# Kernel tuning notes

Measured on AMD Instinct MI355X. Metric: run time of the kernel, lower is better.

## Reference

```python
import math
import jax, jax.numpy as jnp
from jax import lax

D_MODEL = 1024
BATCH = 1
SEQ = 16384
DEPTH = 2

GRID_W = 64
CTX_LEN = 256
HEAD_DIM = 64
ROPE_THETA = 10000.0
ROPE_FREQS = HEAD_DIM // 4
Q_BLOCK = 128
RMS_EPS = 1e-6

CONV_W = D_MODEL // 2
GQA_HEADS = 8
KV_HEADS = 2
GQA_W = GQA_HEADS * HEAD_DIM
KV_W = KV_HEADS * HEAD_DIM
EV_IN = 3 * CONV_W + GQA_W + 2 * KV_W
EV_SPLITS = [CONV_W, 2 * CONV_W, 3 * CONV_W, 3 * CONV_W + GQA_W, 3 * CONV_W + GQA_W + KV_W]
EV_KV_OFF = 3 * CONV_W + GQA_W
EV_OUT = CONV_W + GQA_W

S5_W = D_MODEL // 2
S5_GROUP_CH = 16
S5_GROUPS = S5_W // S5_GROUP_CH
S5_STATE = 64
S5_DT_MIN = 1e-3
S5_DT_MAX = 1e-1
DIFF_HEADS = 4
DIFF_W = DIFF_HEADS * 2 * HEAD_DIM
OD_IN = S5_W + 3 * DIFF_W
OD_SPLITS = [S5_W, S5_W + DIFF_W, S5_W + 2 * DIFF_W]
OD_K_OFF = S5_W + DIFF_W
OD_OUT = S5_W + DIFF_W

D_FF = 2816

N_EVEN = (DEPTH + 1) // 2
N_ODD = DEPTH // 2
F32 = jnp.float32


def rmsnorm(x, g, eps=RMS_EPS):
    xf = x.astype(F32)
    y = xf * lax.rsqrt(jnp.mean(xf * xf, axis=-1, keepdims=True) + eps)
    return (y * g.astype(F32)).astype(x.dtype)


def modulate(x, g, shift, scale):
    return rmsnorm(x, g) * (1 + scale) + shift


def dwconv3(x, w):
    xp = jnp.pad(x, ((0, 0), (1, 1), (0, 0)))
    return xp[:, :-2] * w[0] + xp[:, 1:-1] * w[1] + xp[:, 2:] * w[2]


def rope_tables(rows):
    row = jnp.repeat(jnp.arange(rows, dtype=F32), GRID_W)
    col = jnp.tile(jnp.arange(GRID_W, dtype=F32), rows)
    inv = ROPE_THETA ** (-jnp.arange(ROPE_FREQS, dtype=F32) / ROPE_FREQS)
    ang = jnp.concatenate([row[:, None] * inv, col[:, None] * inv], axis=-1)
    return jnp.cos(ang), jnp.sin(ang)


def apply_rope(x, cos, sin):
    half = x.shape[-1] // 2
    bshape = (1, x.shape[1]) + (1,) * (x.ndim - 3) + (half,)
    cs = cos.reshape(bshape)
    sn = sin.reshape(bshape)
    xf = x.astype(F32).reshape(x.shape[:-1] + (half, 2))
    xe, xo = xf[..., 0], xf[..., 1]
    out = jnp.stack([xe * cs - xo * sn, xe * sn + xo * cs], axis=-1)
    return out.reshape(x.shape).astype(x.dtype)


def _blocks(x):
    b, l = x.shape[:2]
    return jnp.moveaxis(x.reshape((b, l // Q_BLOCK, Q_BLOCK) + x.shape[2:]), 1, 0)


def _unblocks(y):
    nb, b, qb = y.shape[:3]
    return jnp.moveaxis(y, 0, 1).reshape((b, nb * qb) + y.shape[3:])


def gqa_attention(q, k, v):
    b, l, h, d = q.shape
    kvh = k.shape[2]
    qg = q.reshape(b, l, kvh, h // kvh, d)
    scale = d ** -0.5

    def one_block(qb):
        s = jnp.einsum('bqkgd,bskd->bkgqs', qb, k).astype(F32) * scale
        p = jax.nn.softmax(s, axis=-1).astype(v.dtype)
        return jnp.einsum('bkgqs,bskd->bqkgd', p, v)

    o = _unblocks(lax.map(one_block, _blocks(qg)))
    return o.reshape(b, l, h * d)


def diff_attention(q, k, v, lam):
    scale = q.shape[-1] ** -0.5

    def one_block(qb):
        s = jnp.einsum('bqhcd,bshcd->bhcqs', qb, k).astype(F32) * scale
        p = jax.nn.softmax(s, axis=-1)
        a = (p[:, :, 0] - lam * p[:, :, 1]).astype(v.dtype)
        return jnp.einsum('bhqs,bshe->bqhe', a, v)

    return _unblocks(lax.map(one_block, _blocks(q)))


def s5_discretise(a_re, a_im, log_dt, b_re, b_im):
    dt = jnp.exp(log_dt)[:, None]
    mag = jnp.exp(a_re * dt)
    ab_re = mag * jnp.cos(a_im * dt)
    ab_im = mag * jnp.sin(a_im * dt)
    nr, ni = ab_re - 1.0, ab_im
    den = a_re * a_re + a_im * a_im
    cr = ((nr * a_re + ni * a_im) / den)[..., None]
    ci = ((ni * a_re - nr * a_im) / den)[..., None]
    bb_re = cr * b_re - ci * b_im
    bb_im = cr * b_im + ci * b_re
    return ab_re, ab_im, bb_re, bb_im


def _complex_affine_combine(e1, e2):
    a1r, a1i, b1r, b1i = e1
    a2r, a2i, b2r, b2i = e2
    return (a2r * a1r - a2i * a1i,
            a2r * a1i + a2i * a1r,
            a2r * b1r - a2i * b1i + b2r,
            a2r * b1i + a2i * b1r + b2i)


def s5_scan(bu_re, bu_im, ab_re, ab_im, h0, reverse):
    if h0 is not None:
        h0r, h0i = h0
        edge = -1 if reverse else 0
        bu_re = bu_re.at[:, edge].add(ab_re * h0r - ab_im * h0i)
        bu_im = bu_im.at[:, edge].add(ab_re * h0i + ab_im * h0r)
    a_re = jnp.broadcast_to(ab_re, bu_re.shape)
    a_im = jnp.broadcast_to(ab_im, bu_im.shape)
    _, _, hr, hi = lax.associative_scan(_complex_affine_combine, (a_re, a_im, bu_re, bu_im),
                                        reverse=reverse, axis=1)
    return hr, hi


def s5_input(ug, bb_re, bb_im):
    return (jnp.einsum('blgh,gph->blgp', ug, bb_re), jnp.einsum('blgh,gph->blgp', ug, bb_im))


def s5_readout(hr, hi, c_re, c_im):
    b, l, g, _ = hr.shape
    y = jnp.einsum('gcp,blgp->blgc', c_re, hr) - jnp.einsum('gcp,blgp->blgc', c_im, hi)
    return y.reshape(b, l, g * c_re.shape[1])


def s5_glu(y, u, d_skip, glu_w):
    z = jax.nn.gelu(y + d_skip.astype(F32) * u.astype(F32)).astype(u.dtype)
    val, gate = jnp.split(z @ glu_w, 2, axis=-1)
    return val * jax.nn.sigmoid(gate)


def s5_bidirectional(u, uc, a_re, a_im, log_dt, b_re, b_im, c_re, c_im, d_skip, glu_w, ctx_out):
    b, l, _ = u.shape
    ug = u.astype(F32).reshape(b, l, S5_GROUPS, S5_GROUP_CH)
    ucg = uc.astype(F32).reshape(b, uc.shape[1], S5_GROUPS, S5_GROUP_CH)
    ys, ycs = [], []
    for direction in range(2):
        rev = direction == 1
        ab_re, ab_im, bb_re, bb_im = s5_discretise(
            a_re[direction].astype(F32), a_im[direction].astype(F32), log_dt[direction].astype(F32),
            b_re[direction].astype(F32), b_im[direction].astype(F32))
        cr, ci = c_re[direction].astype(F32), c_im[direction].astype(F32)
        hcr, hci = s5_scan(*s5_input(ucg, bb_re, bb_im), ab_re, ab_im, None, rev)
        edge = 0 if rev else -1
        hr, hi = s5_scan(*s5_input(ug, bb_re, bb_im), ab_re, ab_im, (hcr[:, edge], hci[:, edge]), rev)
        ys.append(s5_readout(hr, hi, cr, ci))
        if ctx_out:
            ycs.append(s5_readout(hcr, hci, cr, ci))
    y = s5_glu(ys[0] + ys[1], u, d_skip, glu_w)
    yc = s5_glu(ycs[0] + ycs[1], uc, d_skip, glu_w) if ctx_out else None
    return y, yc


def conv_ffn(h, w_up, conv_w, conv_b, w_down):
    u = dwconv3(h @ w_up, conv_w) + conv_b
    a, g = jnp.split(u, 2, axis=-1)
    return (a * jax.nn.silu(g)) @ w_down


def mixer_conv_gqa(h, hc, w_in, conv_w, q_g, k_g, w_out, cos, sin, ctx_out):
    b, l, _ = h.shape
    cl = hc.shape[1]
    gb, gc, hv, q, k, v = jnp.split(h @ w_in, EV_SPLITS, axis=-1)
    y_conv = gb * dwconv3(gc * hv, conv_w)
    q = apply_rope(rmsnorm(q.reshape(b, l, GQA_HEADS, HEAD_DIM), q_g), cos, sin)
    k = apply_rope(rmsnorm(k.reshape(b, l, KV_HEADS, HEAD_DIM), k_g), cos, sin)
    v = v.reshape(b, l, KV_HEADS, HEAD_DIM)
    if ctx_out:
        cgb, cgc, chv, cq, ck, cv = jnp.split(hc @ w_in, EV_SPLITS, axis=-1)
    else:
        ck, cv = jnp.split(hc @ w_in[:, EV_KV_OFF:], [KV_W], axis=-1)
    kc = rmsnorm(ck.reshape(b, cl, KV_HEADS, HEAD_DIM), k_g)
    vc = cv.reshape(b, cl, KV_HEADS, HEAD_DIM)
    y_att = gqa_attention(q, jnp.concatenate([kc, k], axis=1), jnp.concatenate([vc, v], axis=1))
    y = jnp.concatenate([y_conv, y_att], axis=-1) @ w_out
    if not ctx_out:
        return y, None
    yc_conv = cgb * dwconv3(cgc * chv, conv_w)
    qc = rmsnorm(cq.reshape(b, cl, GQA_HEADS, HEAD_DIM), q_g)
    yc_att = gqa_attention(qc, kc, vc)
    yc = jnp.concatenate([yc_conv, yc_att], axis=-1) @ w_out
    return y, yc


def mixer_s5_diff(h, hc, w_in, a_re, a_im, log_dt, b_re, b_im, c_re, c_im, d_skip, glu_w,
                  lam_q1, lam_k1, lam_q2, lam_k2, subln_g, w_out, cos, sin, lam_init, ctx_out):
    b, l, _ = h.shape
    cl = hc.shape[1]
    u, q, k, v = jnp.split(h @ w_in, OD_SPLITS, axis=-1)
    if ctx_out:
        uc, qc, kc, vc = jnp.split(hc @ w_in, OD_SPLITS, axis=-1)
    else:
        uc = hc @ w_in[:, :S5_W]
        kc, vc = jnp.split(hc @ w_in[:, OD_K_OFF:], 2, axis=-1)
    y_s5, yc_s5 = s5_bidirectional(u, uc, a_re, a_im, log_dt, b_re, b_im, c_re, c_im, d_skip, glu_w, ctx_out)

    lam = (jnp.exp(jnp.sum(lam_q1.astype(F32) * lam_k1.astype(F32)))
           - jnp.exp(jnp.sum(lam_q2.astype(F32) * lam_k2.astype(F32))) + lam_init)
    q = apply_rope(q.reshape(b, l, DIFF_HEADS, 2, HEAD_DIM), cos, sin)
    k = apply_rope(k.reshape(b, l, DIFF_HEADS, 2, HEAD_DIM), cos, sin)
    v = v.reshape(b, l, DIFF_HEADS, 2 * HEAD_DIM)
    kc = kc.reshape(b, cl, DIFF_HEADS, 2, HEAD_DIM)
    vc = vc.reshape(b, cl, DIFF_HEADS, 2 * HEAD_DIM)
    o = diff_attention(q, jnp.concatenate([kc, k], axis=1), jnp.concatenate([vc, v], axis=1), lam)
    y_att = (rmsnorm(o, subln_g) * (1.0 - lam_init)).reshape(b, l, DIFF_W)
    y = jnp.concatenate([y_s5, y_att], axis=-1) @ w_out
    if not ctx_out:
        return y, None
    oc = diff_attention(qc.reshape(b, cl, DIFF_HEADS, 2, HEAD_DIM), kc, vc, lam)
    yc_att = (rmsnorm(oc, subln_g) * (1.0 - lam_init)).reshape(b, cl, DIFF_W)
    yc = jnp.concatenate([yc_s5, yc_att], axis=-1) @ w_out
    return y, yc


def setup_inputs(seed: int = 0) -> dict:
    key = jax.random.key(seed)
    ks = iter(jax.random.split(key, 40))

    def nrm(shape, std):
        return std * jax.random.normal(next(ks), shape, F32)

    def gain(shape):
        return 1.0 + nrm(shape, 0.02)

    d, ne, no = D_MODEL, N_EVEN, N_ODD
    p = {}
    p['x'] = nrm((BATCH, SEQ, d), 1.0)
    p['c'] = nrm((BATCH, d), 1.0)
    p['ctx'] = nrm((BATCH, CTX_LEN, d), 1.0)
# ... rest of the reference not shown
```

## Files before the change

### kernel.hip

```cpp
#include <hip/hip_runtime.h>
#include <hip/hip_cooperative_groups.h>
#include <stdint.h>
#include <stdio.h>
namespace cg = cooperative_groups;

#define DI __device__ __forceinline__
typedef unsigned short u16;
typedef short bf16x8 __attribute__((ext_vector_type(8)));
typedef float f32x16 __attribute__((ext_vector_type(16)));
typedef float f32x4 __attribute__((ext_vector_type(4)));
typedef __bf16 bf2_t __attribute__((ext_vector_type(2)));
typedef float f2_t __attribute__((ext_vector_type(2)));

constexpr int DM = 1024;
constexpr int LSEQ = 16384;
constexpr int CTXN = 256;
constexpr int MT = LSEQ + CTXN;
constexpr int DFF = 2816;
constexpr int NCHUNK = MT / 64;
constexpr int LDS_BYTES = 77824;
#ifndef REP_A
#define REP_A 1
#endif
#ifndef REP_G
#define REP_G 1
#endif
#ifndef REP_O
#define REP_O 1
#endif
#ifndef REP_P
#define REP_P 1
#endif
#ifndef REP_S
#define REP_S 1
#endif
constexpr float LOG2E = 1.4426950408889634f;

DI unsigned pk2(float a, float b) { f2_t v = {a, b}; bf2_t r = __builtin_convertvector(v, bf2_t); return __builtin_bit_cast(unsigned, r); }
DI u16 f2bf(float a) { return (u16)(pk2(a, 0.f) & 0xffffu); }
DI float bflo(unsigned v) { return __uint_as_float(v << 16); }
DI float bfhi(unsigned v) { return __uint_as_float(v & 0xffff0000u); }
DI float bf2f(u16 v) { return __uint_as_float(((unsigned)v) << 16); }
DI int crow(int i, int h) { return (i & 3) + 8 * (i >> 2) + 4 * h; }
DI float wsum(float v) {
  v += __shfl_xor(v, 32); v += __shfl_xor(v, 16); v += __shfl_xor(v, 8);
  v += __shfl_xor(v, 4); v += __shfl_xor(v, 2); v += __shfl_xor(v, 1); return v;
}
DI float hsum32(float v) {
  v += __shfl_xor(v, 16); v += __shfl_xor(v, 8); v += __shfl_xor(v, 4); v += __shfl_xor(v, 2); v += __shfl_xor(v, 1); return v;
}
DI float silu_f(float x) { return x / (1.f + __expf(-x)); }
DI float sigmoid_f(float x) { return 1.f / (1.f + __expf(-x)); }
DI float gelu_tanh(float x) {
  float a = 0.7978845608028654f * (x + 0.044715f * x * x * x);
  float t = 1.f - 2.f / (__expf(2.f * a) + 1.f);
  return 0.5f * x * (1.f + t);
}
// ... 25 lines not shown
    if (n < 512) return (n >> 5) * 64 + (n & 31);
    int m = n - 512; return (m >> 5) * 64 + 32 + (m & 31);
  }
  return n;
}

DI void transpose_tile(const float* __restrict__ W, int K, int N, u16* __restrict__ Wt, int kind, int tile, float* sm) {
  const int nN = N >> 6;
  const int k0 = (tile / nN) * 64, n0 = (tile % nN) * 64;
  const int tid = threadIdx.x;
  for (int r = tid >> 6; r < 64; r += 4) sm[r * 65 + (tid & 63)] = W[(size_t)(k0 + r) * N + n0 + (tid & 63)];
  __syncthreads();
  const int kk = (tid & 31) * 2;
  for (int n = tid >> 5; n < 64; n += 8) {
    unsigned v = pk2(sm[kk * 65 + n], sm[(kk + 1) * 65 + n]);
    *(unsigned*)(Wt + (size_t)perm_row(kind, n0 + n) * K + k0 + kk) = v;
  }
  __syncthreads();
}

DI void phase_prep_weights(const Params& p, char* smem) {
  float* sm = (float*)smem;
  const float* srcs[9] = {p.ev_w_in, p.ev_w_out, p.ffn_w_up, p.ffn_w_down, p.od_w_in, p.glu_w, p.od_w_out,
                          p.ffn_w_up + (size_t)DM * 2 * DFF, p.ffn_w_down + (size_t)DFF * DM};
  u16* dsts[9] = {p.wt_in0, p.wt_out0, p.wt_up0, p.wt_dn0, p.wt_in1, p.wt_glu, p.wt_out1, p.wt_up1, p.wt_dn1};
  const int Ks[9] = {1024, 1024, 1024, DFF, 1024, 512, 1024, 1024, DFF};
  const int Ns[9] = {2304, 1024, 2 * DFF, 1024, 2048, 1024, 1024, 2 * DFF, 1024};
  const int kinds[9] = {0, 0, 1, 0, 0, 2, 0, 1, 0};
  int total = 0;
#pragma unroll
  for (int i = 0; i < 9; ++i) total += (Ks[i] >> 6) * (Ns[i] >> 6);
// ... 75 lines not shown
      for (int j = 0; j < 4; ++j) ss += xv[j].x * xv[j].x + xv[j].y * xv[j].y + xv[j].z * xv[j].z + xv[j].w * xv[j].w;
      ss = wsum(ss);
      const float rinv = rsqrtf(ss * (1.f / DM) + 1e-6f);
      const float* sh = modh + (size_t)(isc ? 6 : 0) * DM + shift_idx * DM;
      const float* sc = sh + DM;
#pragma unroll
      for (int j = 0; j < 4; ++j) {
        float4 g = *(const float4*)(gpre + j * 256 + lane * 4);
        float4 s1 = *(const float4*)(sh + j * 256 + lane * 4);
        float4 s2 = *(const float4*)(sc + j * 256 + lane * 4);
        float h0 = xv[j].x * rinv * g.x * (1.f + s2.x) + s1.x;
        float h1 = xv[j].y * rinv * g.y * (1.f + s2.y) + s1.y;
        float h2 = xv[j].z * rinv * g.z * (1.f + s2.z) + s1.z;
        float h3 = xv[j].w * rinv * g.w * (1.f + s2.w) + s1.w;
        uint2 o; o.x = pk2(h0, h1); o.y = pk2(h2, h3);
        *(uint2*)(Hout + (size_t)row * DM + j * 256 + lane * 4) = o;
      }
    }
  }
}

enum { EPI_SPLIT = 0, EPI_F32 = 1, EPI_GLU = 2, EPI_FFNUP = 3 };
struct GemmDesc {
  const u16* A; const u16* Bt; int lda; int K; int nN; int tm0; int nM;
  void* d0; void* d1; int ld0; int ld1; int split;
  const float* cw; const float* cb;
  const u16* zrow;
};

template <int MODE>
DI void gemm_tile(const GemmDesc& g, char* smem, int tmi, int tn) {
  const int tid = threadIdx.x, lane = tid & 63, w = tid >> 6, h = lane >> 5, l31 = lane & 31;
  const int wm = w >> 1, wn = w & 1;
  constexpr int ASZ = 256 * 64, BSZ = 128 * 64, STG = ASZ + BSZ;
  int seq_base = 0, seq_len = MT, vrow0 = tmi * 256;
  if (MODE == EPI_FFNUP) {
    if (tmi < 2) { seq_base = 0; seq_len = CTXN; vrow0 = 254 * tmi - 1; }
    else { seq_base = CTXN; seq_len = LSEQ; vrow0 = 254 * (tmi - 2) - 1; }
  }
  const int gkc = ((tid & 3) ^ ((tid >> 4) & 3)) * 8;
  const u16* arow[4];
#pragma unroll
  for (int j = 0; j < 4; ++j) {
    const int r = (tid >> 2) + 64 * j;
    if (MODE == EPI_FFNUP) {
      const int v = vrow0 + r;
      arow[j] = (v >= 0 && v < seq_len) ? g.A + (size_t)(seq_base + v) * g.lda + gkc : g.zrow + gkc;
    } else {
      arow[j] = g.A + (size_t)(vrow0 + r) * g.lda + gkc;
    }
  }
  const u16* brow[2];
#pragma unroll
  for (int j = 0; j < 2; ++j) brow[j] = g.Bt + (size_t)(tn * 128 + (tid >> 2) + 64 * j) * g.K + gkc;
  f32x16 acc[4][2];
#pragma unroll
  for (int a = 0; a < 4; ++a)
#pragma unroll
    for (int b = 0; b < 2; ++b)
#pragma unroll
      for (int i = 0; i < 16; ++i) acc[a][b][i] = 0.f;

  const int nk = g.K >> 5;
  char* dma_dst = smem + (w * 64) * 16;
#define G_DMA(kt, stg) { char* d_ = dma_dst + (stg) * STG; \
    __builtin_amdgcn_global_load_lds((const unsigned*)(arow[0] + (kt) * 32), (unsigned*)(d_), 16, 0, 0); \
    __builtin_amdgcn_global_load_lds((const unsigned*)(arow[1] + (kt) * 32), (unsigned*)(d_ + 4096), 16, 0, 0); \
    __builtin_amdgcn_global_load_lds((const unsigned*)(arow[2] + (kt) * 32), (unsigned*)(d_ + 8192), 16, 0, 0); \
    __builtin_amdgcn_global_load_lds((const unsigned*)(arow[3] + (kt) * 32), (unsigned*)(d_ + 12288), 16, 0, 0); \
    __builtin_amdgcn_global_load_lds((const unsigned*)(brow[0] + (kt) * 32), (unsigned*)(d_ + ASZ), 16, 0, 0); \
    __builtin_amdgcn_global_load_lds((const unsigned*)(brow[1] + (kt) * 32), (unsigned*)(d_ + ASZ + 4096), 16, 0, 0); }
  const int sw = (l31 >> 2) & 3;
  const int aoff0 = (wm * 128 + l31) * 64 + ((h ^ sw) * 16);
  const int aoff1 = (wm * 128 + l31) * 64 + (((2 + h) ^ sw) * 16);
  const int boff0 = ASZ + (wn * 64 + l31) * 64 + ((h ^ sw) * 16);
  const int boff1 = ASZ + (wn * 64 + l31) * 64 + (((2 + h) ^ sw) * 16);
#define G_COMPUTE(stg) { const char* sb_ = smem + (stg) * STG; \
    _Pragma("unroll") for (int ks = 0; ks < 2; ++ks) { \
      bf16x8 af[4], bf[2]; \
      _Pragma("unroll") for (int mi = 0; mi < 4; ++mi) af[mi] = *(const bf16x8*)(sb_ + (ks ? aoff1 : aoff0) + mi * 32 * 64); \
      _Pragma("unroll") for (int ni = 0; ni < 2; ++ni) bf[ni] = *(const bf16x8*)(sb_ + (ks ? boff1 : boff0) + ni * 32 * 64); \
      _Pragma("unroll") for (int mi = 0; mi < 4; ++mi) \
        _Pragma("unroll") for (int ni = 0; ni < 2; ++ni) acc[mi][ni] = MFMA32(af[mi], bf[ni], acc[mi][ni]); \
    } }
#define RAW_BARRIER() { asm volatile("s_waitcnt lgkmcnt(0)" ::: "memory"); __builtin_amdgcn_s_barrier(); }
  G_DMA(0, 0);
  G_DMA(1, 1);
  int stg = 0;
  for (int kt = 0; kt < nk - 1; ++kt) {
    asm volatile("s_waitcnt vmcnt(6)" ::: "memory");
    RAW_BARRIER();
    if (kt + 2 < nk) { const int s2 = (stg == 0) ? 2 : stg - 1; G_DMA(kt + 2, s2); }
    G_COMPUTE(stg);
    stg = (stg == 2) ? 0 : stg + 1;
  }
  asm volatile("s_waitcnt vmcnt(0)" ::: "memory");
  RAW_BARRIER();
  G_COMPUTE(stg);
  __syncthreads();
  const int rbase = tmi * 256 + wm * 128;
  const int cbase = tn * 128 + wn * 64;
  char* wl = smem + w * 19456;
  if (MODE == EPI_F32) {
    float* dst = (float*)g.d0;
    float* lf = (float*)wl;
#pragma unroll
    for (int mi = 0; mi < 4; ++mi) {
#pragma unroll
      for (int ni = 0; ni < 2; ++ni)
#pragma unroll
        for (int i = 0; i < 16; ++i) lf[crow(i, h) * 68 + ni * 32 + l31] = acc[mi][ni][i];
#pragma unroll
      for (int it = 0; it < 8; ++it) {
        const int r = it * 4 + (lane >> 4), c4 = (lane & 15) * 4;
// ... 18 lines not shown
        *(uint4*)(dst + (size_t)(rbase + mi * 32 + r) * ld + cc + c8) = v;
      }
    }
  } else if (MODE == EPI_GLU) {
    u16* dst = (u16*)g.d0;
    const int col0 = (tn * 2 + wn) * 32;
    u16* lh = (u16*)wl;
#pragma unroll
    for (int mi = 0; mi < 4; ++mi) {
#pragma unroll
      for (int i = 0; i < 16; ++i) lh[crow(i, h) * 40 + l31] = f2bf(acc[mi][0][i] * sigmoid_f(acc[mi][1][i]));
#pragma unroll
      for (int it = 0; it < 2; ++it) {
        const int r = it * 16 + (lane >> 2), c8 = (lane & 3) * 8;
        uint4 v = *(const uint4*)(lh + r * 40 + c8);
        *(uint4*)(dst + (size_t)(rbase + mi * 32 + r) * g.ld0 + col0 + c8) = v;
      }
    }
  } else {
    u16* T = (u16*)smem;
#pragma unroll
    for (int mi = 0; mi < 4; ++mi)
#pragma unroll
      for (int ni = 0; ni < 2; ++ni)
#pragma unroll
        for (int i = 0; i < 16; ++i)
          T[(wm * 128 + mi * 32 + crow(i, h)) * 136 + wn * 64 + ni * 32 + l31] = f2bf(acc[mi][ni][i]);
    __syncthreads();
    {
      const int cg8 = (tid & 7) * 8, r0 = (tid >> 3) * 8;
      const int fa = tn * 64 + cg8, fg = DFF + fa;
// ... 22 lines not shown
#pragma unroll
      for (int rr = 0; rr < 8; ++rr) {
        const int r = r0 + rr;
        const int rn = (r < 255) ? r + 1 : 255;
        ld8(rn, cg8, an); ld8(rn, 64 + cg8, gn);
        const int v = vrow0 + r;
        if (r >= 1 && r <= 254 && v < seq_len) {
          float o[8];
#pragma unroll
          for (int e = 0; e < 8; ++e) {
            const float av = wa[0][e] * ap[e] + wa[1][e] * ac[e] + wa[2][e] * an[e] + ba[e];
            const float gv = wg[0][e] * gp[e] + wg[1][e] * gc[e] + wg[2][e] * gn[e] + bg[e];
            o[e] = av * silu_f(gv);
          }
          uint4 ov; ov.x = pk2(o[0], o[1]); ov.y = pk2(o[2], o[3]); ov.z = pk2(o[4], o[5]); ov.w = pk2(o[6], o[7]);
          *(uint4*)(dst + (size_t)(seq_base + v) * DFF + fa) = ov;
        }
#pragma unroll
        for (int e = 0; e < 8; ++e) { ap[e] = ac[e]; ac[e] = an[e]; gp[e] = gc[e]; gc[e] = gn[e]; }
      }
    }
  }
  __syncthreads();
}

template <int MODE>
DI void phase_gemm(const GemmDesc& g, char* smem) {
  const int ntiles = g.nM * g.nN;
  const int per = gridDim.x >> 3;
  const int slot = (blockIdx.x & 7) * per + (blockIdx.x >> 3);
  for (int q0 = slot; q0 < ntiles * REP_G; q0 += gridDim.x) {
// ... 81 lines not shown
    unsigned gb = *(const unsigned*)(gr + c);
    unsigned c1 = *(const unsigned*)(gr + 512 + c), v1 = *(const unsigned*)(gr + 1024 + c);
    float m1a = bflo(c1) * bflo(v1), m1b = bfhi(c1) * bfhi(v1);
    float m0a = 0.f, m0b = 0.f, m2a = 0.f, m2b = 0.f;
    if (!first) {
      unsigned c0 = *(const unsigned*)(gr - 1536 + 512 + c), v0 = *(const unsigned*)(gr - 1536 + 1024 + c);
      m0a = bflo(c0) * bflo(v0); m0b = bfhi(c0) * bfhi(v0);
    }
    if (!last) {
      unsigned c2 = *(const unsigned*)(gr + 1536 + 512 + c), v2 = *(const unsigned*)(gr + 1536 + 1024 + c);
      m2a = bflo(c2) * bflo(v2); m2b = bfhi(c2) * bfhi(v2);
    }
    const float* cw = p.ev_conv_w;
    float ya = bflo(gb) * (cw[c] * m0a + cw[512 + c] * m1a + cw[1024 + c] * m2a);
    float yb = bfhi(gb) * (cw[c + 1] * m0b + cw[512 + c + 1] * m1b + cw[1024 + c + 1] * m2b);
    *(unsigned*)(A2 + (size_t)row * DM + c) = pk2(ya, yb);
  }
}

DI int kperm(int r) { return (r & 0x13) | ((r & 4) << 1) | ((r & 8) >> 1); }

template <int DV, int NCOMP>
DI void attn_task(char* smem, const u16* __restrict__ Qb, const u16* __restrict__ Kb, const u16* __restrict__ Vt,
                  int qh, int kslot, int q0w, int kh0, int vhead, int nkt, u16* __restrict__ A2, int ocol,
                  float lam, float lam_init, const float* __restrict__ subln) {
  const int tid = threadIdx.x, lane = tid & 63, w = tid >> 6, h = lane >> 5, l31 = lane & 31;
  constexpr int KT = 64 * 144;
  constexpr int STG = NCOMP * KT + DV * 144;
  constexpr int NDB = DV / 32;
  bf16x8 qf[4];
  {
    const u16* qp = Qb + ((size_t)qh * MT + q0w + l31) * 64 + h * 8;
#pragma unroll
    for (int ks = 0; ks < 4; ++ks) qf[ks] = *(const bf16x8*)(qp + ks * 16);
  }
  f32x16 O[NDB];
#pragma unroll
  for (int d = 0; d < NDB; ++d)
#pragma unroll
    for (int i = 0; i < 16; ++i) O[d][i] = 0.f;
  float m = -1e30f, lsum = 0.f;
  uint4 kr0, kr1, kr2, kr3, vr0, vr1, vr2, vr3;
  kr2 = kr3 = vr2 = vr3 = make_uint4(0, 0, 0, 0);
  const int skey = (tid & 511) >> 3, spart = tid & 7;
  const u16* kg = Kb + ((size_t)kh0 * MT + skey) * 64 + spart * 8;
  const u16* vg = Vt + ((size_t)vhead * DV + (tid >> 3)) * MT + spart * 8;
  const int ksl = skey * 144 + spart * 16;
  const int vsl = NCOMP * KT + (tid >> 3) * 144 + spart * 16;
#define A_LOAD(kt) { \
    kr0 = *(const uint4*)(kg + (size_t)(kt) * 64 * 64); kr1 = *(const uint4*)(kg + (size_t)(kt) * 64 * 64 + 32 * 64); \
    if (NCOMP == 2) { kr2 = *(const uint4*)(kg + (size_t)MT * 64 + (size_t)(kt) * 64 * 64); kr3 = *(const uint4*)(kg + (size_t)MT * 64 + (size_t)(kt) * 64 * 64 + 32 * 64); } \
    vr0 = *(const uint4*)(vg + (kt) * 64); vr1 = *(const uint4*)(vg + (size_t)32 * MT + (kt) * 64); \
    if (DV == 128) { vr2 = *(const uint4*)(vg + (size_t)64 * MT + (kt) * 64); vr3 = *(const uint4*)(vg + (size_t)96 * MT + (kt) * 64); } }
#define A_WRITE(buf) { char* sb_ = smem + (buf) * STG; \
    *(uint4*)(sb_ + ksl) = kr0; *(uint4*)(sb_ + ksl + 32 * 144) = kr1; \
    if (NCOMP == 2) { *(uint4*)(sb_ + KT + ksl) = kr2; *(uint4*)(sb_ + KT + ksl + 32 * 144) = kr3; } \
    *(uint4*)(sb_ + vsl) = vr0; *(uint4*)(sb_ + vsl + 32 * 144) = vr1; \
    if (DV == 128) { *(uint4*)(sb_ + vsl + 64 * 144) = vr2; *(uint4*)(sb_ + vsl + 96 * 144) = vr3; } }
  A_LOAD(0); A_WRITE(0); __syncthreads();
  for (int kt = 0; kt < nkt; ++kt) {
    const int ktn = (kt + 1 < nkt) ? kt + 1 : kt;
    A_LOAD(ktn);
    __builtin_amdgcn_sched_barrier(0);
    const char* sb = smem + (kt & 1) * STG;
    const char* kp = sb + kslot * KT + kperm(l31) * 144 + h * 16;
    f32x16 S0, S1;
#pragma unroll
    for (int i = 0; i < 16; ++i) { S0[i] = 0.f; S1[i] = 0.f; }
#pragma unroll
    for (int ks = 0; ks < 4; ++ks) {
      bf16x8 a0 = *(const bf16x8*)(kp + ks * 32);
      bf16x8 a1 = *(const bf16x8*)(kp + 32 * 144 + ks * 32);
      S0 = MFMA32(a0, qf[ks], S0);
      S1 = MFMA32(a1, qf[ks], S1);
    }
    float mx = S0[0];
#pragma unroll
    for (int i = 1; i < 16; ++i) mx = fmaxf(mx, S0[i]);
#pragma unroll
    for (int i = 0; i < 16; ++i) mx = fmaxf(mx, S1[i]);
    mx = fmaxf(mx, __shfl_xor(mx, 32));
    const float mnew = fmaxf(m, mx);
    if (__any(mnew > m)) {
      const float alpha = __builtin_amdgcn_exp2f(m - mnew);
      lsum *= alpha;
#pragma unroll
      for (int d = 0; d < NDB; ++d)
#pragma unroll
        for (int i = 0; i < 16; ++i) O[d][i] *= alpha;
      m = mnew;
    }
    float ps = 0.f;
#pragma unroll
    for (int i = 0; i < 16; ++i) { S0[i] = __builtin_amdgcn_exp2f(S0[i] - m); ps += S0[i]; }
#pragma unroll
    for (int i = 0; i < 16; ++i) { S1[i] = __builtin_amdgcn_exp2f(S1[i] - m); ps += S1[i]; }
    lsum += ps;
    bf16x8 pf[4];
#pragma unroll
    for (int s2 = 0; s2 < 2; ++s2) {
      uint4 a, b;
      a.x = pk2(S0[8 * s2], S0[8 * s2 + 1]); a.y = pk2(S0[8 * s2 + 2], S0[8 * s2 + 3]);
      a.z = pk2(S0[8 * s2 + 4], S0[8 * s2 + 5]); a.w = pk2(S0[8 * s2 + 6], S0[8 * s2 + 7]);
      b.x = pk2(S1[8 * s2], S1[8 * s2 + 1]); b.y = pk2(S1[8 * s2 + 2], S1[8 * s2 + 3]);
      b.z = pk2(S1[8 * s2 + 4], S1[8 * s2 + 5]); b.w = pk2(S1[8 * s2 + 6], S1[8 * s2 + 7]);
      pf[s2] = __builtin_bit_cast(bf16x8, a);
      pf[2 + s2] = __builtin_bit_cast(bf16x8, b);
    }
    const char* vp = sb + NCOMP * KT + l31 * 144 + h * 16;
#pragma unroll
    for (int kk = 0; kk < 4; ++kk)
#pragma unroll
      for (int d = 0; d < NDB; ++d) {
        bf16x8 vf = *(const bf16x8*)(vp + d * 32 * 144 + kk * 32);
        O[d] = MFMA32(vf, pf[kk], O[d]);
      }
    A_WRITE((kt + 1) & 1);
    __syncthreads();
  }
  const float ltot = lsum + __shfl_xor(lsum, 32);
  const float inv = 1.f / ltot;
  const int row = q0w + l31;
  if (NCOMP == 1) {
#pragma unroll
    for (int d = 0; d < NDB; ++d)
#pragma unroll
      for (int q = 0; q < 4; ++q) {
        const int dd = d * 32 + 8 * q + 4 * h;
        uint2 v; v.x = pk2(O[d][4 * q] * inv, O[d][4 * q + 1] * inv); v.y = pk2(O[d][4 * q + 2] * inv, O[d][4 * q + 3] * inv);
        *(uint2*)(A2 + (size_t)row * DM + ocol + dd) = v;
      }
  } else {
    float* ox = (float*)smem;
    const int ql = (w >> 1) * 32 + l31;
    if (w & 1) {
#pragma unroll
      for (int d = 0; d < NDB; ++d)
#pragma unroll
        for (int q = 0; q < 4; ++q) {
          const int dd = d * 32 + 8 * q + 4 * h;
          float4 v = make_float4(O[d][4 * q] * inv, O[d][4 * q + 1] * inv, O[d][4 * q + 2] * inv, O[d][4 * q + 3] * inv);
          *(float4*)(ox + ql * 132 + dd) = v;
        }
    }
    __syncthreads();
// ... 8 lines not shown
          O[d][4 * q] = O[d][4 * q] * inv - lam * o2.x;
          O[d][4 * q + 1] = O[d][4 * q + 1] * inv - lam * o2.y;
          O[d][4 * q + 2] = O[d][4 * q + 2] * inv - lam * o2.z;
          O[d][4 * q + 3] = O[d][4 * q + 3] * inv - lam * o2.w;
          ss += O[d][4 * q] * O[d][4 * q] + O[d][4 * q + 1] * O[d][4 * q + 1] + O[d][4 * q + 2] * O[d][4 * q + 2] + O[d][4 * q + 3] * O[d][4 * q + 3];
        }
      ss += __shfl_xor(ss, 32);
      const float r = rsqrtf(ss * (1.f / 128.f) + 1e-6f) * (1.f - lam_init);
#pragma unroll
      for (int d = 0; d < NDB; ++d)
#pragma unroll
        for (int q = 0; q < 4; ++q) {
          const int dd = d * 32 + 8 * q + 4 * h;
          float4 gs = *(const float4*)(subln + dd);
          uint2 v; v.x = pk2(O[d][4 * q] * r * gs.x, O[d][4 * q + 1] * r * gs.y); v.y = pk2(O[d][4 * q + 2] * r * gs.z, O[d][4 * q + 3] * r * gs.w);
          *(uint2*)(A2 + (size_t)row * DM + ocol + dd) = v;
        }
    }
    __syncthreads();
  }
}

DI void s5_coeffs(const Params& p, int dir, int g, int pp, float& abr, float& abi, float& cr, float& ci) {
  const int idx = (dir * 32 + g) * 64 + pp;
  const float dt = expf(p.log_dt[dir * 32 + g]);
  const float are = p.a_re[idx], aim = p.a_im[idx];
  const float mag = expf(are * dt);
  float sn, cs; sincosf(aim * dt, &sn, &cs);
  abr = mag * cs; abi = mag * sn;
  const float nr = abr - 1.f, ni = abi;
  const float den = are * are + aim * aim;
// ... 65 lines not shown
      const float* cs = (isim ? p.c_im : p.c_re) + ((size_t)((dk * 32 + g) * 16 + l15)) * 64 + pp;
      const float sg = isim ? -1.f : 1.f;
      float4 c0 = *(const float4*)cs, c1 = *(const float4*)(cs + 4);
      uint4 bb; bb.x = pk2(sg * c0.x, sg * c0.y); bb.y = pk2(sg * c0.z, sg * c0.w); bb.z = pk2(sg * c1.x, sg * c1.y); bb.w = pk2(sg * c1.z, sg * c1.w);
      bf16x8 bfr = __builtin_bit_cast(bf16x8, bb);
      bf16x8 a0 = *(const bf16x8*)(hm + (gl * 64 + tb0 * 16 + l15) * 264 + k0);
      bf16x8 a1 = *(const bf16x8*)(hm + (gl * 64 + (tb0 + 1) * 16 + l15) * 264 + k0);
      acc0 = MFMA16(a0, bfr, acc0);
      acc1 = MFMA16(a1, bfr, acc1);
    }
    const float dsk = p.d_skip[g * 16 + l15];
#pragma unroll
    for (int j = 0; j < 4; ++j) {
      int t = tb0 * 16 + lq * 4 + j;
      float y = acc0[j] + dsk * su[t * 32 + gl * 16 + l15];
      Z[(size_t)(c * 64 + t) * 512 + g * 16 + l15] = f2bf(gelu_tanh(y));
      t += 16;
      y = acc1[j] + dsk * su[t * 32 + gl * 16 + l15];
      Z[(size_t)(c * 64 + t) * 512 + g * 16 + l15] = f2bf(gelu_tanh(y));
    }
    __syncthreads();
  }
}

DI void s5_carry(const Params& p) {
  if (blockIdx.x >= 16) return;
  const int s = blockIdx.x * 256 + threadIdx.x;
  const int dir = s >> 11, g = (s >> 6) & 31, pp = s & 63;
  float abr, abi, cr, ci;
  s5_coeffs(p, dir, g, pp, abr, abi, cr, ci);
#pragma unroll
  for (int q = 0; q < 6; ++q) { float nr = abr * abr - abi * abi, ni = 2.f * abr * abi; abr = nr; abi = ni; }
  float2* base = (float2*)p.s5s + ((size_t)(dir * 32 + g) * NCHUNK) * 64 + pp;
  float hr = 0.f, hi = 0.f;
// ... 90 lines not shown
    }
  } PHASE_END

  PHASE_BEGIN(5) {
    GemmDesc g{}; g.A = A2; g.Bt = p.wt_out0; g.lda = DM; g.K = DM; g.nN = 8; g.tm0 = 0; g.nM = 65;
    g.d0 = p.Y; g.ld0 = DM;
    phase_gemm<EPI_F32>(g, smem);
  } PHASE_END

  PHASE_BEGIN(6)
    for (int rep = 0; rep < REP_O; ++rep) phase_rows<true, true>(p, 0, MT, p.ctx, p.x, p.xctx, p.out, p.Y, mod0, 2, p.norm_post, mod0, 3, p.norm_pre + DM, p.H);
  PHASE_END

  PHASE_BEGIN(7) {
    GemmDesc g{}; g.A = p.H; g.Bt = p.wt_up0; g.lda = DM; g.K = DM; g.nN = 44; g.tm0 = 0; g.nM = 67;
    g.d0 = p.big; g.cw = p.ffn_conv_w; g.cb = p.ffn_conv_b; g.zrow = (const u16*)(p.bar + 1024);
    phase_gemm<EPI_FFNUP>(g, smem);
  } PHASE_END

  PHASE_BEGIN(8) {
    GemmDesc g{}; g.A = p.big; g.Bt = p.wt_dn0; g.lda = DFF; g.K = DFF; g.nN = 8; g.tm0 = 0; g.nM = 65;
    g.d0 = p.Y; g.ld0 = DM;
    phase_gemm<EPI_F32>(g, smem);
  } PHASE_END

  PHASE_BEGIN(9)
    phase_rows<true, true>(p, 0, MT, p.xctx, p.out, p.xctx, p.out, p.Y, mod0, 5, p.norm_post + DM, mod1, 0, p.norm_pre + 2 * DM, p.H);
  PHASE_END

  u16* U1 = p.big;
  u16* QKV1 = p.big + (size_t)MT * 512;
// ... 42 lines not shown
    phase_gemm<EPI_GLU>(g, smem);
  } PHASE_END

  PHASE_BEGIN(15) {
    GemmDesc g{}; g.A = A2; g.Bt = p.wt_out1; g.lda = DM; g.K = DM; g.nN = 8; g.tm0 = 1; g.nM = 64;
    g.d0 = p.Y; g.ld0 = DM;
    phase_gemm<EPI_F32>(g, smem);
  } PHASE_END

  PHASE_BEGIN(16)
    phase_rows<true, true>(p, CTXN, MT, p.xctx, p.out, p.xctx, p.out, p.Y, mod1, 2, p.norm_post + 2 * DM, mod1, 3, p.norm_pre + 3 * DM, p.H);
  PHASE_END

  PHASE_BEGIN(17) {
    GemmDesc g{}; g.A = p.H; g.Bt = p.wt_up1; g.lda = DM; g.K = DM; g.nN = 44; g.tm0 = 2; g.nM = 65;
    g.d0 = p.big; g.cw = p.ffn_conv_w + 3 * 2 * DFF; g.cb = p.ffn_conv_b + 2 * DFF; g.zrow = (const u16*)(p.bar + 1024);
    phase_gemm<EPI_FFNUP>(g, smem);
  } PHASE_END

  PHASE_BEGIN(18) {
    GemmDesc g{}; g.A = p.big; g.Bt = p.wt_dn1; g.lda = DFF; g.K = DFF; g.nN = 8; g.tm0 = 1; g.nM = 64;
    g.d0 = p.Y; g.ld0 = DM;
    phase_gemm<EPI_F32>(g, smem);
  } PHASE_END

  PHASE_BEGIN(19)
    phase_rows<true, false>(p, CTXN, MT, p.xctx, p.out, p.xctx, p.out, p.Y, mod1, 5, p.norm_post + 3 * DM, nullptr, 0, nullptr, nullptr);
  PHASE_END
}

extern "C" void kernel_launch(void* const* d_in, const int* in_sizes, int n_in, void* d_out, int out_size, void* d_ws,
// ... 46 lines not shown
```

Before: 4.045 ms.

## Tile GEMM operands into 32-column panels, interleave DMA with MFMA, rework softmax

Switches GEMM A/B operands and several producers (rows, conv, attention output, S5 Z, FFN-up output) to a column-panel layout of 32-wide slabs so each k-step reads a contiguous block. The GEMM main loop is hand-scheduled, interleaving the global-to-LDS loads between MFMAs with sched barriers. Attention gets lazy max recentering (only when the max grows by more than 8), folds the negative max into the first MFMA's accumulator, and computes the row sum with an extra MFMA against a ones vector. It also adds a KREP repetition knob for probing. Risks include layout mismatches with consumers not shown here and precision drift from the lazy rescaling.

```diff
diff --git a/kernel.hip b/kernel.hip
--- a/kernel.hip
+++ b/kernel.hip
@@ -31,6 +31,9 @@
 #ifndef REP_P
 #define REP_P 1
 #endif
+#ifndef KREP
+#define KREP 1
+#endif
 #ifndef REP_S
 #define REP_S 1
 #endif
@@ -41,6 +44,7 @@
 DI float bflo(unsigned v) { return __uint_as_float(v << 16); }
 DI float bfhi(unsigned v) { return __uint_as_float(v & 0xffff0000u); }
 DI float bf2f(u16 v) { return __uint_as_float(((unsigned)v) << 16); }
+DI size_t tidx(int col, int row, int nrows) { return ((size_t)(col >> 5) * nrows + row) * 32 + (col & 31); }
 DI int crow(int i, int h) { return (i & 3) + 8 * (i >> 2) + 4 * h; }
 DI float wsum(float v) {
   v += __shfl_xor(v, 32); v += __shfl_xor(v, 16); v += __shfl_xor(v, 8);
@@ -96,7 +100,7 @@
   const int kk = (tid & 31) * 2;
   for (int n = tid >> 5; n < 64; n += 8) {
     unsigned v = pk2(sm[kk * 65 + n], sm[(kk + 1) * 65 + n]);
-    *(unsigned*)(Wt + (size_t)perm_row(kind, n0 + n) * K + k0 + kk) = v;
+    *(unsigned*)(Wt + tidx(k0 + kk, perm_row(kind, n0 + n), N)) = v;
   }
   __syncthreads();
 }
@@ -202,7 +206,7 @@
         float h2 = xv[j].z * rinv * g.z * (1.f + s2.z) + s1.z;
         float h3 = xv[j].w * rinv * g.w * (1.f + s2.w) + s1.w;
         uint2 o; o.x = pk2(h0, h1); o.y = pk2(h2, h3);
-        *(uint2*)(Hout + (size_t)row * DM + j * 256 + lane * 4) = o;
+        *(uint2*)(Hout + tidx(j * 256 + lane * 4, row, MT)) = o;
       }
     }
   }
@@ -228,19 +232,24 @@
   }
   const int gkc = ((tid & 3) ^ ((tid >> 4) & 3)) * 8;
   const u16* arow[4];
+  int astr[4];
 #pragma unroll
   for (int j = 0; j < 4; ++j) {
     const int r = (tid >> 2) + 64 * j;
     if (MODE == EPI_FFNUP) {
       const int v = vrow0 + r;
-      arow[j] = (v >= 0 && v < seq_len) ? g.A + (size_t)(seq_base + v) * g.lda + gkc : g.zrow + gkc;
+      const bool ok = (v >= 0 && v < seq_len);
+      arow[j] = ok ? g.A + (size_t)(seq_base + v) * 32 + gkc : g.zrow + gkc;
+      astr[j] = ok ? MT * 32 : 0;
     } else {
-      arow[j] = g.A + (size_t)(vrow0 + r) * g.lda + gkc;
+      arow[j] = g.A + (size_t)(vrow0 + r) * 32 + gkc;
+      astr[j] = MT * 32;
     }
   }
   const u16* brow[2];
 #pragma unroll
-  for (int j = 0; j < 2; ++j) brow[j] = g.Bt + (size_t)(tn * 128 + (tid >> 2) + 64 * j) * g.K + gkc;
+  for (int j = 0; j < 2; ++j) brow[j] = g.Bt + (size_t)(tn * 128 + (tid >> 2) + 64 * j) * 32 + gkc;
+  const int bstr = g.nN * 128 * 32;
   f32x16 acc[4][2];
 #pragma unroll
   for (int a = 0; a < 4; ++a)
@@ -249,15 +258,16 @@
 #pragma unroll
       for (int i = 0; i < 16; ++i) acc[a][b][i] = 0.f;
 
-  const int nk = g.K >> 5;
+  const int nk0 = g.K >> 5;
+  const int nk = nk0 * KREP;
   char* dma_dst = smem + (w * 64) * 16;
-#define G_DMA(kt, stg) { char* d_ = dma_dst + (stg) * STG; \
-    __builtin_amdgcn_global_load_lds((const unsigned*)(arow[0] + (kt) * 32), (unsigned*)(d_), 16, 0, 0); \
-    __builtin_amdgcn_global_load_lds((const unsigned*)(arow[1] + (kt) * 32), (unsigned*)(d_ + 4096), 16, 0, 0); \
-    __builtin_amdgcn_global_load_lds((const unsigned*)(arow[2] + (kt) * 32), (unsigned*)(d_ + 8192), 16, 0, 0); \
-    __builtin_amdgcn_global_load_lds((const unsigned*)(arow[3] + (kt) * 32), (unsigned*)(d_ + 12288), 16, 0, 0); \
-    __builtin_amdgcn_global_load_lds((const unsigned*)(brow[0] + (kt) * 32), (unsigned*)(d_ + ASZ), 16, 0, 0); \
-    __builtin_amdgcn_global_load_lds((const unsigned*)(brow[1] + (kt) * 32), (unsigned*)(d_ + ASZ + 4096), 16, 0, 0); }
+#define G_DMA(kt_, stg) { char* d_ = dma_dst + (stg) * STG; const int kq_ = (KREP == 1) ? (kt_) : ((kt_) % nk0); \
+    __builtin_amdgcn_global_load_lds((const unsigned*)(arow[0] + (size_t)(kq_) * astr[0]), (unsigned*)(d_), 16, 0, 0); \
+    __builtin_amdgcn_global_load_lds((const unsigned*)(arow[1] + (size_t)(kq_) * astr[1]), (unsigned*)(d_ + 4096), 16, 0, 0); \
+    __builtin_amdgcn_global_load_lds((const unsigned*)(arow[2] + (size_t)(kq_) * astr[2]), (unsigned*)(d_ + 8192), 16, 0, 0); \
+    __builtin_amdgcn_global_load_lds((const unsigned*)(arow[3] + (size_t)(kq_) * astr[3]), (unsigned*)(d_ + 12288), 16, 0, 0); \
+    __builtin_amdgcn_global_load_lds((const unsigned*)(brow[0] + (size_t)(kq_) * bstr), (unsigned*)(d_ + ASZ), 16, 0, 0); \
+    __builtin_amdgcn_global_load_lds((const unsigned*)(brow[1] + (size_t)(kq_) * bstr), (unsigned*)(d_ + ASZ + 4096), 16, 0, 0); }
   const int sw = (l31 >> 2) & 3;
   const int aoff0 = (wm * 128 + l31) * 64 + ((h ^ sw) * 16);
   const int aoff1 = (wm * 128 + l31) * 64 + (((2 + h) ^ sw) * 16);
@@ -275,17 +285,54 @@
   G_DMA(0, 0);
   G_DMA(1, 1);
   int stg = 0;
+#define SB_ __builtin_amdgcn_sched_barrier(0)
+#define DMA1(ptr, off) __builtin_amdgcn_global_load_lds((const unsigned*)(ptr), (unsigned*)(d_ + (off)), 16, 0, 0)
   for (int kt = 0; kt < nk - 1; ++kt) {
     asm volatile("s_waitcnt vmcnt(6)" ::: "memory");
     RAW_BARRIER();
-    if (kt + 2 < nk) { const int s2 = (stg == 0) ? 2 : stg - 1; G_DMA(kt + 2, s2); }
-    G_COMPUTE(stg);
+    const int s2 = (stg == 0) ? 2 : stg - 1;
+    const int kn_ = (kt + 2 < nk) ? kt + 2 : nk - 1;
+    const int kq_ = (KREP == 1) ? kn_ : (kn_ % nk0);
+    char* d_ = dma_dst + s2 * STG;
+    const char* sb_ = smem + stg * STG;
+    bf16x8 af0[4], bf0[2], af1[4], bf1[2];
+#pragma unroll
+    for (int mi = 0; mi < 4; ++mi) af0[mi] = *(const bf16x8*)(sb_ + aoff0 + mi * 32 * 64);
+#pragma unroll
+    for (int ni = 0; ni < 2; ++ni) bf0[ni] = *(const bf16x8*)(sb_ + boff0 + ni * 32 * 64);
+#pragma unroll
+    for (int mi = 0; mi < 4; ++mi) af1[mi] = *(const bf16x8*)(sb_ + aoff1 + mi * 32 * 64);
+#pragma unroll
+    for (int ni = 0; ni < 2; ++ni) bf1[ni] = *(const bf16x8*)(sb_ + boff1 + ni * 32 * 64);
+    SB_;
+    acc[0][0] = MFMA32(af0[0], bf0[0], acc[0][0]); acc[0][1] = MFMA32(af0[0], bf0[1], acc[0][1]); SB_;
+    DMA1(arow[0] + (size_t)kq_ * astr[0], 0); SB_;
+    acc[1][0] = MFMA32(af0[1], bf0[0], acc[1][0]); acc[1][1] = MFMA32(af0[1], bf0[1], acc[1][1]); SB_;
+    DMA1(arow[1] + (size_t)kq_ * astr[1], 4096); SB_;
+    acc[2][0] = MFMA32(af0[2], bf0[0], acc[2][0]); acc[2][1] = MFMA32(af0[2], bf0[1], acc[2][1]); SB_;
+    DMA1(arow[2] + (size_t)kq_ * astr[2], 8192); SB_;
+    acc[3][0] = MFMA32(af0[3], bf0[0], acc[3][0]); acc[3][1] = MFMA32(af0[3], bf0[1], acc[3][1]); SB_;
+    DMA1(arow[3] + (size_t)kq_ * astr[3], 12288); SB_;
+    acc[0][0] = MFMA32(af1[0], bf1[0], acc[0][0]); acc[0][1] = MFMA32(af1[0], bf1[1], acc[0][1]); SB_;
+    DMA1(brow[0] + (size_t)kq_ * bstr, ASZ); SB_;
+    acc[1][0] = MFMA32(af1[1], bf1[0], acc[1][0]); acc[1][1] = MFMA32(af1[1], bf1[1], acc[1][1]); SB_;
+    DMA1(brow[1] + (size_t)kq_ * bstr, ASZ + 4096); SB_;
+    acc[2][0] = MFMA32(af1[2], bf1[0], acc[2][0]); acc[2][1] = MFMA32(af1[2], bf1[1], acc[2][1]);
+    acc[3][0] = MFMA32(af1[3], bf1[0], acc[3][0]); acc[3][1] = MFMA32(af1[3], bf1[1], acc[3][1]);
     stg = (stg == 2) ? 0 : stg + 1;
   }
   asm volatile("s_waitcnt vmcnt(0)" ::: "memory");
   RAW_BARRIER();
   G_COMPUTE(stg);
   __syncthreads();
+  if (KREP == 2) {
+#pragma unroll
+    for (int a = 0; a < 4; ++a)
+#pragma unroll
+      for (int b = 0; b < 2; ++b)
+#pragma unroll
+        for (int i = 0; i < 16; ++i) acc[a][b][i] *= 0.5f;
+  }
   const int rbase = tmi * 256 + wm * 128;
   const int cbase = tn * 128 + wn * 64;
   char* wl = smem + w * 19456;
@@ -334,7 +381,7 @@
       for (int it = 0; it < 2; ++it) {
         const int r = it * 16 + (lane >> 2), c8 = (lane & 3) * 8;
         uint4 v = *(const uint4*)(lh + r * 40 + c8);
-        *(uint4*)(dst + (size_t)(rbase + mi * 32 + r) * g.ld0 + col0 + c8) = v;
+        *(uint4*)(dst + tidx(col0 + c8, rbase + mi * 32 + r, MT)) = v;
       }
     }
   } else {
@@ -387,7 +434,7 @@
             o[e] = av * silu_f(gv);
           }
           uint4 ov; ov.x = pk2(o[0], o[1]); ov.y = pk2(o[2], o[3]); ov.z = pk2(o[4], o[5]); ov.w = pk2(o[6], o[7]);
-          *(uint4*)(dst + (size_t)(seq_base + v) * DFF + fa) = ov;
+          *(uint4*)(dst + tidx(fa, seq_base + v, MT)) = ov;
         }
 #pragma unroll
         for (int e = 0; e < 8; ++e) { ap[e] = ac[e]; ac[e] = an[e]; gp[e] = gc[e]; gc[e] = gn[e]; }
@@ -499,7 +546,7 @@
     const float* cw = p.ev_conv_w;
     float ya = bflo(gb) * (cw[c] * m0a + cw[512 + c] * m1a + cw[1024 + c] * m2a);
     float yb = bfhi(gb) * (cw[c + 1] * m0b + cw[512 + c + 1] * m1b + cw[1024 + c + 1] * m2b);
-    *(unsigned*)(A2 + (size_t)row * DM + c) = pk2(ya, yb);
+    *(unsigned*)(A2 + tidx(c, row, MT)) = pk2(ya, yb);
   }
 }
 
@@ -524,7 +571,16 @@
   for (int d = 0; d < NDB; ++d)
 #pragma unroll
     for (int i = 0; i < 16; ++i) O[d][i] = 0.f;
-  float m = -1e30f, lsum = 0.f;
+  float m = 0.f, lsum = 0.f;
+  f32x16 negm, Lacc;
+#pragma unroll
+  for (int i = 0; i < 16; ++i) { negm[i] = 0.f; Lacc[i] = 0.f; }
+  bf16x8 ones;
+  {
+    const short ov = (l31 == 0) ? (short)0x3F80 : (short)0;
+#pragma unroll
+    for (int j = 0; j < 8; ++j) ones[j] = ov;
+  }
   uint4 kr0, kr1, kr2, kr3, vr0, vr1, vr2, vr3;
   kr2 = kr3 = vr2 = vr3 = make_uint4(0, 0, 0, 0);
   const int skey = (tid & 511) >> 3, spart = tid & 7;
@@ -550,37 +606,56 @@
     const char* sb = smem + (kt & 1) * STG;
     const char* kp = sb + kslot * KT + kperm(l31) * 144 + h * 16;
     f32x16 S0, S1;
-#pragma unroll
-    for (int i = 0; i < 16; ++i) { S0[i] = 0.f; S1[i] = 0.f; }
-#pragma unroll
-    for (int ks = 0; ks < 4; ++ks) {
+    {
+      bf16x8 a0 = *(const bf16x8*)(kp);
+      bf16x8 a1 = *(const bf16x8*)(kp + 32 * 144);
+      if (NCOMP == 1) { S0 = MFMA32(a0, qf[0], negm); S1 = MFMA32(a1, qf[0], negm); }
+      else {
+        f32x16 z;
+#pragma unroll
+        for (int i = 0; i < 16; ++i) z[i] = 0.f;
+        S0 = MFMA32(a0, qf[0], z); S1 = MFMA32(a1, qf[0], z);
+      }
+    }
+#pragma unroll
+    for (int ks = 1; ks < 4; ++ks) {
       bf16x8 a0 = *(const bf16x8*)(kp + ks * 32);
       bf16x8 a1 = *(const bf16x8*)(kp + 32 * 144 + ks * 32);
       S0 = MFMA32(a0, qf[ks], S0);
       S1 = MFMA32(a1, qf[ks], S1);
     }
-    float mx = S0[0];
-#pragma unroll
-    for (int i = 1; i < 16; ++i) mx = fmaxf(mx, S0[i]);
-#pragma unroll
-    for (int i = 0; i < 16; ++i) mx = fmaxf(mx, S1[i]);
+    float mx = fmaxf(S0[0], S1[0]);
+#pragma unroll
+    for (int i = 1; i < 16; ++i) mx = fmaxf(mx, fmaxf(S0[i], S1[i]));
     mx = fmaxf(mx, __shfl_xor(mx, 32));
-    const float mnew = fmaxf(m, mx);
-    if (__any(mnew > m)) {
-      const float alpha = __builtin_amdgcn_exp2f(m - mnew);
+    if (NCOMP == 2) mx -= m;
+    const bool recentre = (kt == 0) || (mx > 8.f);
+    if (__any(recentre)) {
+      const float delta = recentre ? mx : 0.f;
+      const float alpha = __builtin_amdgcn_exp2f(-delta);
+      m += delta;
       lsum *= alpha;
+      if (NCOMP == 1) {
+#pragma unroll
+        for (int i = 0; i < 16; ++i) { negm[i] = -m; S0[i] -= delta; S1[i] -= delta; }
+        Lacc[0] *= alpha;
+      }
 #pragma unroll
       for (int d = 0; d < NDB; ++d)
 #pragma unroll
         for (int i = 0; i < 16; ++i) O[d][i] *= alpha;
-      m = mnew;
-    }
-    float ps = 0.f;
-#pragma unroll
-    for (int i = 0; i < 16; ++i) { S0[i] = __builtin_amdgcn_exp2f(S0[i] - m); ps += S0[i]; }
-#pragma unroll
-    for (int i = 0; i < 16; ++i) { S1[i] = __builtin_amdgcn_exp2f(S1[i] - m); ps += S1[i]; }
-    lsum += ps;
+    }
+    if (NCOMP == 1) {
+#pragma unroll
+      for (int i = 0; i < 16; ++i) { S0[i] = __builtin_amdgcn_exp2f(S0[i]); S1[i] = __builtin_amdgcn_exp2f(S1[i]); }
+    } else {
+      float ps = 0.f;
+#pragma unroll
+      for (int i = 0; i < 16; ++i) { S0[i] = __builtin_amdgcn_exp2f(S0[i] - m); ps += S0[i]; }
+#pragma unroll
+      for (int i = 0; i < 16; ++i) { S1[i] = __builtin_amdgcn_exp2f(S1[i] - m); ps += S1[i]; }
+      lsum += ps;
+    }
     bf16x8 pf[4];
 #pragma unroll
     for (int s2 = 0; s2 < 2; ++s2) {
@@ -600,10 +675,14 @@
         bf16x8 vf = *(const bf16x8*)(vp + d * 32 * 144 + kk * 32);
         O[d] = MFMA32(vf, pf[kk], O[d]);
       }
+    if (NCOMP == 1) {
+#pragma unroll
+      for (int kk = 0; kk < 4; ++kk) Lacc = MFMA32(ones, pf[kk], Lacc);
+    }
     A_WRITE((kt + 1) & 1);
     __syncthreads();
   }
-  const float ltot = lsum + __shfl_xor(lsum, 32);
+  const float ltot = (NCOMP == 1) ? __shfl(Lacc[0], l31) : lsum + __shfl_xor(lsum, 32);
   const float inv = 1.f / ltot;
   const int row = q0w + l31;
   if (NCOMP == 1) {
@@ -613,7 +692,7 @@
       for (int q = 0; q < 4; ++q) {
         const int dd = d * 32 + 8 * q + 4 * h;
         uint2 v; v.x = pk2(O[d][4 * q] * inv, O[d][4 * q + 1] * inv); v.y = pk2(O[d][4 * q + 2] * inv, O[d][4 * q + 3] * inv);
-        *(uint2*)(A2 + (size_t)row * DM + ocol + dd) = v;
+        *(uint2*)(A2 + tidx(ocol + dd, row, MT)) = v;
       }
   } else {
     float* ox = (float*)smem;
@@ -652,7 +731,7 @@
           const int dd = d * 32 + 8 * q + 4 * h;
           float4 gs = *(const float4*)(subln + dd);
           uint2 v; v.x = pk2(O[d][4 * q] * r * gs.x, O[d][4 * q + 1] * r * gs.y); v.y = pk2(O[d][4 * q + 2] * r * gs.z, O[d][4 * q + 3] * r * gs.w);
-          *(uint2*)(A2 + (size_t)row * DM + ocol + dd) = v;
+          *(uint2*)(A2 + tidx(ocol + dd, row, MT)) = v;
         }
     }
     __syncthreads();
@@ -748,10 +827,10 @@
     for (int j = 0; j < 4; ++j) {
       int t = tb0 * 16 + lq * 4 + j;
       float y = acc0[j] + dsk * su[t * 32 + gl * 16 + l15];
-      Z[(size_t)(c * 64 + t) * 512 + g * 16 + l15] = f2bf(gelu_tanh(y));
+      Z[tidx(g * 16 + l15, c * 64 + t, MT)] = f2bf(gelu_tanh(y));
       t += 16;
       y = acc1[j] + dsk * su[t * 32 + gl * 16 + l15];
-      Z[(size_t)(c * 64 + t) * 512 + g * 16 + l15] = f2bf(gelu_tanh(y));
+      Z[tidx(g * 16 + l15, c * 64 + t, MT)] = f2bf(gelu_tanh(y));
     }
     __syncthreads();
   }
@@ -872,7 +951,7 @@
 
   PHASE_BEGIN(7) {
     GemmDesc g{}; g.A = p.H; g.Bt = p.wt_up0; g.lda = DM; g.K = DM; g.nN = 44; g.tm0 = 0; g.nM = 67;
-    g.d0 = p.big; g.cw = p.ffn_conv_w; g.cb = p.ffn_conv_b; g.zrow = (const u16*)(p.bar + 1024);
+    g.d0 = p.big; g.cw = p.ffn_conv_w; g.cb = p.ffn_conv_b; g.zrow = (const u16*)(p.bar + 1536);
     phase_gemm<EPI_FFNUP>(g, smem);
   } PHASE_END
 
@@ -945,7 +1024,7 @@
 
   PHASE_BEGIN(17) {
     GemmDesc g{}; g.A = p.H; g.Bt = p.wt_up1; g.lda = DM; g.K = DM; g.nN = 44; g.tm0 = 2; g.nM = 65;
-    g.d0 = p.big; g.cw = p.ffn_conv_w + 3 * 2 * DFF; g.cb = p.ffn_conv_b + 2 * DFF; g.zrow = (const u16*)(p.bar + 1024);
+    g.d0 = p.big; g.cw = p.ffn_conv_w + 3 * 2 * DFF; g.cb = p.ffn_conv_b + 2 * DFF; g.zrow = (const u16*)(p.bar + 1536);
     phase_gemm<EPI_FFNUP>(g, smem);
   } PHASE_END
 
```

After: 3.943 ms. 1.03x faster.
